# Performance work log

Measured on AMD Instinct MI355X. Metric: run time of the kernel, lower is better.

Reference implementation:

```python
import jax
import jax.numpy as jnp
from jax import lax

D_MODEL = 1024
BATCH = 4
SEQ = 8192
DEPTH = 2

CTX_LEN = 256
GRID_W = 64
N_BRANCH = 3
BRANCH_W = 512
MLA_HEADS = 8
MLA_NOPE = 64
MLA_ROPE = 32
MLA_QK = MLA_NOPE + MLA_ROPE
MLA_V = BRANCH_W // MLA_HEADS
MLA_Q_LORA = 256
MLA_KV_LORA = 128
GLA_HEADS = 4
GLA_DK = (D_MODEL // 2) // GLA_HEADS
GLA_DV = BRANCH_W // GLA_HEADS
GLA_GATE_RANK = 16
GLA_GATE_NORMALIZER = 16.0
RET_HEADS = 4
RET_DK = BRANCH_W // RET_HEADS
RET_DV = BRANCH_W // RET_HEADS
D_FF = 2816
CONV_W = 3
CHUNK = 64
Q_BLOCK = 128
ROPE_THETA = 10000.0
RET_THETA = 10000.0
EPS = 1e-6
F32 = jnp.float32

IN_LAYOUT = (
    ('mla_q', MLA_Q_LORA),
    ('mla_kv', MLA_KV_LORA),
    ('mla_kr', MLA_ROPE),
    ('gla_q', GLA_HEADS * GLA_DK),
    ('gla_k', GLA_HEADS * GLA_DK),
    ('gla_v', GLA_HEADS * GLA_DV),
    ('gla_g', GLA_HEADS * GLA_DV),
    ('gla_rf', GLA_GATE_RANK),
    ('gla_rb', GLA_GATE_RANK),
    ('ret_q', RET_HEADS * RET_DK),
    ('ret_k', RET_HEADS * RET_DK),
    ('ret_v', RET_HEADS * RET_DV),
    ('ret_g', RET_HEADS * RET_DV),
    ('gate_mla', D_MODEL),
    ('gate_gla', D_MODEL),
    ('gate_ret', D_MODEL),
)
N_IN = sum(width for _, width in IN_LAYOUT)
CTX_SIDE = ('mla_kv', 'mla_kr', 'gla_k', 'gla_v', 'gla_rf', 'gla_rb', 'ret_k', 'ret_v')
QUERY_SIDE = ('mla_q', 'gla_q', 'gla_g', 'ret_q', 'ret_g', 'gate_mla', 'gate_gla', 'gate_ret')


def rms_norm(x, w=None):
    x32 = x.astype(F32)
    y = x32 * lax.rsqrt(jnp.mean(x32 * x32, axis=-1, keepdims=True) + EPS)
    if w is not None:
        y = y * w.astype(F32)
    return y.astype(x.dtype)


def modulate(x, shift, scale):
    return x * (1 + scale) + shift


def split_heads(t, n_heads):
    b, s, _ = t.shape
    return t.reshape(b, s, n_heads, -1).transpose(0, 2, 1, 3)


def merge_heads(t):
    b, h, s, d = t.shape
    return t.transpose(0, 2, 1, 3).reshape(b, s, h * d)


def in_proj(a, w, names):
    out, start = {}, 0
    for name, width in IN_LAYOUT:
        if name in names:
            out[name] = a @ w[:, start:start + width]
        start += width
    return out


def rope_tables(pos, dim, theta):
    inv = theta ** (-jnp.arange(dim // 2, dtype=F32) * 2.0 / dim)
    ang = pos.astype(F32)[:, None] * inv[None, :]
    return jnp.cos(ang), jnp.sin(ang)


def retention_tables(pos):
    inv = 1.0 / (RET_THETA ** jnp.linspace(0.0, 1.0, RET_DK // 2, dtype=F32))
    ang = pos.astype(F32)[:, None] * inv[None, :]
    return jnp.cos(ang), jnp.sin(ang)


def rotate_half(x, cos, sin):
    n = x.shape[-1] // 2
    x1, x2 = x[..., :n], x[..., n:]
    return jnp.concatenate([x1 * cos - x2 * sin, x1 * sin + x2 * cos], axis=-1).astype(x.dtype)


def axial_rope(x, tabs):
    cos_r, sin_r, cos_c, sin_c = tabs
    half = x.shape[-1] // 2
    return jnp.concatenate([rotate_half(x[..., :half], cos_r, sin_r),
                            rotate_half(x[..., half:], cos_c, sin_c)], axis=-1)


def mla_rope(t, tabs):
    if tabs is None:
        return t
    return jnp.concatenate([t[..., :MLA_NOPE], axial_rope(t[..., MLA_NOPE:], tabs)], axis=-1)


def mla_queries(cq, q_norm_a, w_qb, q_norm, tabs):
    q = split_heads(rms_norm(cq, q_norm_a) @ w_qb, MLA_HEADS)
    return mla_rope(rms_norm(q, q_norm), tabs)


def mla_keys_values(ckv, kr, kv_norm_a, w_kvb, k_norm, tabs):
    kv = split_heads(rms_norm(ckv, kv_norm_a) @ w_kvb, MLA_HEADS)
    b, h, t, _ = kv.shape
    k_rope = jnp.broadcast_to(kr[:, None], (b, h, t, MLA_ROPE))
    k = rms_norm(jnp.concatenate([kv[..., :MLA_NOPE], k_rope], axis=-1), k_norm)
    return mla_rope(k, tabs), kv[..., MLA_NOPE:]


def attend(q, k, v):
    s = jnp.einsum('bhqd,bhkd->bhqk', q, k, preferred_element_type=F32) * (MLA_QK ** -0.5)
    p = jax.nn.softmax(s, axis=-1).astype(v.dtype)
    return jnp.einsum('bhqk,bhkd->bhqd', p, v)


def blocked_attend(q, k, v):
    b, h, s, d = q.shape
    qb = jnp.moveaxis(q.reshape(b, h, s // Q_BLOCK, Q_BLOCK, d), 2, 0)
    ob = lax.map(lambda qi: attend(qi, k, v), qb)
    return jnp.moveaxis(ob, 0, 2).reshape(b, h, s, v.shape[-1])


def chunk_mask(inclusive):
    idx = jnp.arange(CHUNK)
    return idx[:, None] >= idx[None, :] if inclusive else idx[:, None] > idx[None, :]


def gla_chunk_scan(q, k, v, log_a, s0, inclusive):
    b_, h, t, dk = k.shape
    dv = v.shape[-1]
    n = t // CHUNK
    kc = k.reshape(b_, h, n, CHUNK, dk).astype(F32)
    vc = v.reshape(b_, h, n, CHUNK, dv).astype(F32)
    cum = jnp.cumsum(log_a.reshape(b_, h, n, CHUNK, dk).astype(F32), axis=3)
    cum_last = cum[:, :, :, -1]
    inc = jnp.einsum('bhnjd,bhnjv->bhndv', kc * jnp.exp(cum_last[:, :, :, None] - cum), vc)

    def step(s, xs):
        decay, u = xs
        return decay[..., None] * s + u, s

    s_final, s_start = lax.scan(step, s0, (jnp.moveaxis(jnp.exp(cum_last), 2, 0), jnp.moveaxis(inc, 2, 0)))
    if q is None:
        return None, s_final
    s_start = jnp.moveaxis(s_start, 0, 2)
    q_dec = q.reshape(b_, h, n, CHUNK, dk).astype(F32) * jnp.exp(cum)
    att = jnp.einsum('bhnid,bhnjd->bhnij', q_dec, kc * jnp.exp(-cum))
    att = jnp.where(chunk_mask(inclusive), att, 0.0)
    o = jnp.einsum('bhnij,bhnjv->bhniv', att, vc) + jnp.einsum('bhnid,bhndv->bhniv', q_dec, s_start)
    return o.reshape(b_, h, t, dv).astype(v.dtype), s_final


def ret_chunk_scan(q, k, v, log_g, s0, inclusive):
    b_, h, t, dk = k.shape
    dv = v.shape[-1]
    n = t // CHUNK
    idx = jnp.arange(CHUNK, dtype=F32)
    lg = log_g.astype(F32)
    kc = k.reshape(b_, h, n, CHUNK, dk).astype(F32)
    vc = v.reshape(b_, h, n, CHUNK, dv).astype(F32)
    zeta = jnp.exp((CHUNK - 1 - idx)[None, :] * lg[:, None])
    inc = jnp.einsum('bhnjd,bhnjv->bhndv', kc * zeta[None, :, None, :, None], vc)
    g_chunk = jnp.exp(CHUNK * lg)[None, :, None, None]

    def step(s, u):
        return g_chunk * s + u, s

    s_final, s_start = lax.scan(step, s0, jnp.moveaxis(inc, 2, 0))
    if q is None:
        return None, s_final
    s_start = jnp.moveaxis(s_start, 0, 2)
    mask = chunk_mask(inclusive)
    rel = jnp.where(mask, idx[:, None] - idx[None, :], 0.0)
    dmat = jnp.where(mask[None], jnp.exp(rel[None] * lg[:, None, None]), 0.0)
    xi = jnp.exp((idx + 1.0)[None, :] * lg[:, None])
    qc = q.reshape(b_, h, n, CHUNK, dk).astype(F32)
    att = jnp.einsum('bhnid,bhnjd->bhnij', qc, kc) * dmat[None, :, None]
    o = (jnp.einsum('bhnij,bhnjv->bhniv', att, vc)
         + jnp.einsum('bhnid,bhndv->bhniv', qc, s_start) * xi[None, :, None, :, None])
    return o.reshape(b_, h, t, dv).astype(v.dtype), s_final


def scan_both_directions(chunk_fn, q, k, v, dec_f, dec_b, s_f, s_b, per_token_decay):
    rev = lambda t: None if t is None else jnp.flip(t, axis=2)
    o_f, s_f = chunk_fn(q, k, v, dec_f, s_f, True)
    o_b, s_b = chunk_fn(rev(q), rev(k), rev(v), rev(dec_b) if per_token_decay else dec_b, s_b, False)
    o = None if q is None else o_f + rev(o_b)
    return o, s_f, s_b


def gla_log_decay(r, w2, b):
    return jax.nn.log_sigmoid((r @ w2 + b).astype(F32)) / GLA_GATE_NORMALIZER


def gated_head_norm(o, g, w):
    return merge_heads(rms_norm(o, w)).astype(g.dtype) * jax.nn.silu(g)


def gated_merge(ys, gs, b_gate, w_branch, w_out):
    out = None
    for n in range(N_BRANCH):
        term = jax.nn.sigmoid(gs[n] + b_gate[n]) * (ys[n] @ w_branch[n])
        out = term if out is None else out + term
    return out @ w_out


def token_mixers(a, ac, need_ctx, lat_tabs, ret_lat_tabs, ret_ctx_tabs, w_in, b_gate,
                 mla_q_norm_a, mla_w_qb, mla_kv_norm_a, mla_w_kvb, mla_q_norm, mla_k_norm,
                 gla_w_gk2, gla_b_gk, gla_o_norm, ret_decay, w_branch, w_out):
    bsz = a.shape[0]
    p = in_proj(a, w_in, CTX_SIDE + QUERY_SIDE)
    pc = in_proj(ac, w_in, CTX_SIDE + QUERY_SIDE if need_ctx else CTX_SIDE)

    k_c, v_c = mla_keys_values(pc['mla_kv'], pc['mla_kr'], mla_kv_norm_a, mla_w_kvb, mla_k_norm, None)
    k_l, v_l = mla_keys_values(p['mla_kv'], p['mla_kr'], mla_kv_norm_a, mla_w_kvb, mla_k_norm, lat_tabs)
    q_l = mla_queries(p['mla_q'], mla_q_norm_a, mla_w_qb, mla_q_norm, lat_tabs)
    y_mla = merge_heads(blocked_attend(q_l, jnp.concatenate([k_c, k_l], axis=2),
                                       jnp.concatenate([v_c, v_l], axis=2)))

    def gla_inputs(z, with_q):
        q = split_heads(z['gla_q'], GLA_HEADS) * (GLA_DK ** -0.5) if with_q else None
        k = split_heads(z['gla_k'], GLA_HEADS)
        v = split_heads(z['gla_v'], GLA_HEADS)
        la_f = split_heads(gla_log_decay(z['gla_rf'], gla_w_gk2[0], gla_b_gk[0]), GLA_HEADS)
        la_b = split_heads(gla_log_decay(z['gla_rb'], gla_w_gk2[1], gla_b_gk[1]), GLA_HEADS)
        return q, k, v, la_f, la_b

    zg = jnp.zeros((bsz, GLA_HEADS, GLA_DK, GLA_DV), F32)
    o_gc, sg_f, sg_b = scan_both_directions(gla_chunk_scan, *gla_inputs(pc, need_ctx), zg, zg, True)
    o_gl, _, _ = scan_both_directions(gla_chunk_scan, *gla_inputs(p, True), sg_f, sg_b, True)
    y_gla = gated_head_norm(o_gl, p['gla_g'], gla_o_norm)

    log_g = -jnp.exp(ret_decay.astype(F32))

    def ret_inputs(z, tabs, with_q):
        q = rotate_half(split_heads(z['ret_q'], RET_HEADS), *tabs) if with_q else None
        k = rotate_half(split_heads(z['ret_k'], RET_HEADS), *tabs) * (RET_DK ** -0.5)
        v = split_heads(z['ret_v'], RET_HEADS)
        return q, k, v

    zr = jnp.zeros((bsz, RET_HEADS, RET_DK, RET_DV), F32)
    o_rc, sr_f, sr_b = scan_both_directions(ret_chunk_scan, *ret_inputs(pc, ret_ctx_tabs, need_ctx),
                                            log_g[0], log_g[1], zr, zr, False)
    o_rl, _, _ = scan_both_directions(ret_chunk_scan, *ret_inputs(p, ret_lat_tabs, True),
                                      log_g[0], log_g[1], sr_f, sr_b, False)
    y_ret = gated_head_norm(o_rl, p['ret_g'], None)

    y = gated_merge((y_mla, y_gla, y_ret), (p['gate_mla'], p['gate_gla'], p['gate_ret']),
                    b_gate, w_branch, w_out)
    if not need_ctx:
        return y, None
    q_c = mla_queries(pc['mla_q'], mla_q_norm_a, mla_w_qb, mla_q_norm, None)
    y_c = gated_merge((merge_heads(attend(q_c, k_c, v_c)),
                       gated_head_norm(o_gc, pc['gla_g'], gla_o_norm),
                       gated_head_norm(o_rc, pc['ret_g'], None)),
                      (pc['gate_mla'], pc['gate_gla'], pc['gate_ret']), b_gate, w_branch, w_out)
    return y, y_c

# ... rest of the reference not shown
```

## Files before the change

### kernel.hip

```cpp
#include <hip/hip_runtime.h>
#include <hip/hip_bf16.h>
#include <hip/hip_cooperative_groups.h>
#include <cstdio>
#include <cstdint>
namespace cg = cooperative_groups;
#define DI __device__ __forceinline__
#define LAS __attribute__((address_space(3)))
namespace pg8 {
#define PG8_LAS __attribute__((address_space(3)))
typedef unsigned short bf16_t;
typedef short bf16x8 __attribute__((ext_vector_type(8)));
typedef float f32x4 __attribute__((ext_vector_type(4)));
typedef unsigned u32x4 __attribute__((ext_vector_type(4)));
constexpr int BM = 256, BK = 64, HALF = 128, HTB = HALF * BK * 2  , STAGE_BYTES = 8 * HTB, NXCD = 8, WGM = 8;

__host__ __device__ __forceinline__ int lds_byte(int r, int c) { const int st = (r >> 4) * 2 + (c >> 5), rr = r & 15, cc = c & 31, ob = rr * 64 + cc * 2; return st * 1024 + (ob ^ (((ob >> 9) & 1) << 5)); }
__host__ __device__ __forceinline__ void stage_rc(int b, int& R, int& C) { const int st = b / 1024, sb = b % 1024, swz = sb ^ (((sb >> 9) & 1) << 5); R = (st >> 1) * 16 + swz / 64; C = (st & 1) * 32 + (swz % 64) / 2; }
__host__ __device__ __forceinline__ int perm32(int rho) { const int n = rho >> 4, i = rho & 15; return 8 * (i >> 2) + 4 * n + (i & 3); }

struct Unit { int pm, pn; };
struct Gemm { const bf16_t* A; const bf16_t* Bt; int M, N, K, lda; };

struct StaticOrder {
    int nM, nN, nwg, G, c;
// ... 116 lines not shown
    if constexpr (!ALIGN_EPI) { if (wr == 0) PG8_BAR; }
    PG8_BAR;
    if constexpr (Epi::AFTER_DRAIN) { E.fused(acc, cur, wr, wc, fr, fq, lds, wid, lane); S.done(cur); }
#undef PG8_SA
#undef PG8_SB
#undef PG8_STAGE
#undef PG8_LDA
#undef PG8_LDB
#undef PG8_MMA
#undef PG8_WAIT_V
#undef PG8_WAIT_L
#undef PG8_BAR
#undef PG8_SCHED
}
}

typedef unsigned short bf16_t;
typedef short bf16x8 __attribute__((ext_vector_type(8)));
typedef short s16x4 __attribute__((ext_vector_type(4)));
typedef float f32x4 __attribute__((ext_vector_type(4)));
typedef float f32x2 __attribute__((ext_vector_type(2)));
typedef float f32x16 __attribute__((ext_vector_type(16)));
typedef unsigned u32x4 __attribute__((ext_vector_type(4)));
typedef unsigned u32x2 __attribute__((ext_vector_type(2)));

constexpr int DM = 1024, NB = 4, SEQ = 8192, CTX = 256, TL = NB * SEQ, TC = NB * CTX, TA = TL + TC;
constexpr int DFF = 2816, NIN = 7616;
constexpr float EPS = 1e-6f;
constexpr int NTHREADS = 512, NWAVES = 8;

constexpr size_t al256(size_t x) { return (x + 255) / 256 * 256; }
constexpr size_t WS_MOD = 0;
constexpr size_t WS_PAR = al256(WS_MOD + (size_t)2 * 5 * 6144 * 4);
constexpr size_t WS_BAR = al256(WS_PAR + (size_t)1024 * 256);
constexpr size_t WS_ROPE = al256(WS_BAR + (size_t)3456 * 4);
constexpr size_t WS_ROT = al256(WS_ROPE + (size_t)192 * 8 * 8);
constexpr size_t WS_HC  = al256(WS_ROT + (size_t)8448 * 64 * 8);
constexpr size_t WS_WT  = al256(WS_HC + (size_t)TC * DM * 4);
constexpr size_t WT_IN = 0, WT_QB = WT_IN + (size_t)7680 * 1024, WT_KVB = WT_QB + (size_t)768 * 256, WT_BR = WT_KVB + (size_t)1024 * 128,
                 WT_OUT = WT_BR + (size_t)3 * 1024 * 512, WT_MIX_END = WT_OUT + (size_t)1024 * 1024;
constexpr size_t WT_F1 = 0, WT_F2 = (size_t)5632 * 1024, WT_FFN_END = WT_F2 + (size_t)1024 * 2816;
constexpr size_t WT_ELEMS = WT_MIX_END > WT_FFN_END ? WT_MIX_END : WT_FFN_END;
constexpr size_t WS_A   = al256(WS_WT + WT_ELEMS * 2);
constexpr size_t WS_SM  = al256(WS_A + (size_t)TA * 1024 * 2);
constexpr size_t WS_Q   = al256(WS_SM + (size_t)TA * 512 * 2);
constexpr size_t WS_R4  = al256(WS_Q + (size_t)TA * 768 * 2);
constexpr size_t WS_K   = WS_R4;
constexpr size_t WS_V   = al256(WS_K + (size_t)TA * 768 * 2);
constexpr size_t WS_OF  = al256(WS_R4 + (size_t)TA * 3072 * 2);
constexpr size_t WS_OB  = al256(WS_OF + (size_t)TA * 1024 * 2);
constexpr size_t WS_END_MIX = al256(WS_OB + (size_t)TA * 1024 * 2);
constexpr size_t WS_G   = WS_SM;
constexpr size_t WS_U   = al256(WS_G + (size_t)TA * DFF * 2);
constexpr size_t WS_END_FFN = al256(WS_U + (size_t)TA * DFF * 2);
constexpr size_t WS_NEED = WS_END_MIX > WS_END_FFN ? WS_END_MIX : WS_END_FFN;
static_assert(WS_V + (size_t)TA * 512 * 2 <= WS_OF, "K/V overlay must fit in R4");

constexpr int LDS_BYTES = 148 * 1024;
constexpr int LDS_BARW = LDS_BYTES - 16;

struct Params { const float* in[26]; float* out; unsigned char* ws; int ph_lo, ph_hi; };
enum { I_X = 0, I_C, I_CTX, I_CCTX, I_WADA, I_BADA, I_N1W, I_N2W, I_WIN, I_BGATE, I_QNA, I_WQB, I_KVNA, I_WKVB, I_QN, I_KN, I_GK2, I_BGK, I_GON, I_RDEC, I_WBR, I_WOUT, I_WF1, I_WDW, I_BDW, I_WF2 };

DI float bflo(unsigned w) { return __uint_as_float(w << 16); }
DI float bfhi(unsigned w) { return __uint_as_float(w & 0xffff0000u); }
DI float bf2f(bf16_t x) { return __uint_as_float((unsigned)x << 16); }
DI unsigned pk2(float lo, float hi) { unsigned r; asm volatile("v_cvt_pk_bf16_f32 %0, %1, %2" : "=v"(r) : "v"(lo), "v"(hi)); return r; }
DI bf16_t f2bf(float x) { return (bf16_t)(pk2(x, 0.f) & 0xffffu); }
DI float wave_sum(float v) {
#pragma unroll
    for (int o = 1; o < 64; o <<= 1) v += __shfl_xor(v, o);
    return v;
}
DI float sigmoidf_(float x) { return 1.f / (1.f + __expf(-x)); }
DI void unpack8(u32x4 w, float* f) { f[0] = bflo(w.x); f[1] = bfhi(w.x); f[2] = bflo(w.y); f[3] = bfhi(w.y); f[4] = bflo(w.z); f[5] = bfhi(w.z); f[6] = bflo(w.w); f[7] = bfhi(w.w); }
DI u32x4 pack8(const float* f) { u32x4 w; w.x = pk2(f[0], f[1]); w.y = pk2(f[2], f[3]); w.z = pk2(f[4], f[5]); w.w = pk2(f[6], f[7]); return w; }

DI void rowinfo(int m, int& b, int& pos, int& isctx) {
    if (m < TL) { b = m >> 13; pos = m & 8191; isctx = 0; } else { const int j = m - TL; b = j >> 8; pos = j & 255; isctx = 1; }
}

DI void phase_prologue(const Params& P, LAS unsigned char* lds) {
    const int tid = threadIdx.x, wave = tid >> 6, lane = tid & 63;
    LAS float* cond = (LAS float*)lds;
    LAS float* part = cond + 5 * 1024;
    const float* c = P.in[I_C]; const float* cc = P.in[I_CCTX];
    for (int i = tid; i < 5 * 1024; i += NTHREADS) { const int r = i >> 10, k = i & 1023; const float v = r < 4 ? c[r * 1024 + k] : cc[k]; cond[i] = v / (1.f + expf(-v)); }
    __syncthreads();
    float* MOD = (float*)(P.ws + WS_MOD);
    for (int item = blockIdx.x; item < 192; item += gridDim.x) {
        const int l = item / 96, j0 = (item % 96) * 64;
        const float* W = P.in[I_WADA] + (size_t)l * 1024 * 6144 + j0 + lane;
        float a0 = 0.f, a1 = 0.f, a2 = 0.f, a3 = 0.f, a4 = 0.f;
        for (int k = wave * 128; k < wave * 128 + 128; ++k) {
            const float w = W[(size_t)k * 6144];
            a0 += cond[k] * w; a1 += cond[1024 + k] * w; a2 += cond[2048 + k] * w; a3 += cond[3072 + k] * w; a4 += cond[4096 + k] * w;
        }
        part[(wave * 5 + 0) * 64 + lane] = a0; part[(wave * 5 + 1) * 64 + lane] = a1; part[(wave * 5 + 2) * 64 + lane] = a2;
        part[(wave * 5 + 3) * 64 + lane] = a3; part[(wave * 5 + 4) * 64 + lane] = a4;
        __syncthreads();
        if (tid < 320) { const int r = tid >> 6; float s = 0.f;
            for (int w = 0; w < 8; ++w) s += part[(w * 5 + r) * 64 + lane];
            MOD[(size_t)(l * 5 + r) * 6144 + j0 + lane] = s + P.in[I_BADA][l * 6144 + j0 + lane]; }
        __syncthreads();
    }
    { f32x2* ROPE = (f32x2*)(P.ws + WS_ROPE);
      for (int i = blockIdx.x * NTHREADS + tid; i < 192 * 8; i += gridDim.x * NTHREADS) { const int p = i >> 3, f = i & 7; const float pos = (float)(p < 128 ? p : p - 128);
          const float inv = powf(10000.0f, -(float)f * 0.125f); float s, co; sincosf(pos * inv, &s, &co); ROPE[i] = (f32x2){co, s}; } }
    f32x2* ROT = (f32x2*)(P.ws + WS_ROT);
    for (int i = blockIdx.x * NTHREADS + tid; i < 8448 * 64; i += gridDim.x * NTHREADS) {
        const int pos = i >> 6, j = i & 63;
        const float inv = 1.0f / powf(10000.0f, (float)j / 63.0f);
        const float ang = (float)pos * inv; float s, co; sincosf(ang, &s, &co);
        ROT[i] = (f32x2){co, s};
    }
}

DI int wmap(int id, int n) {
    switch (id) {
    case 1: if (n < 416) return n; if (n < 448) return 2464 + (n - 416); return -1;
    case 2: { if (n < 1536) return 416 + n;
              if (n < 2560) { const int base = n < 2048 ? 2496 : 3008; const int j = (n - 1536) & 511; const int hh = j >> 7, v = j & 127, g = v >> 3, e = v & 7;
                              const int d = e < 4 ? 4 * g + e : 64 + 4 * g + (e - 4); return base + hh * 128 + d; }
              return 3520 + (n - 2560); }
    case 3: if (n < 512) return 1952 + n; if (n < 1024) return 4032 + (n - 512); return 4544 + (n - 1024);
    case 4: if (n < 512) return (n >> 6) * 96 + (n & 63); { const int j = n - 512; return (j >> 5) * 96 + 64 + (j & 31); }
    case 5: if (n < 512) return (n >> 6) * 128 + (n & 63); { const int j = n - 512; return (j >> 6) * 128 + 64 + (j & 63); }
    default: return n;
    }
}
struct TJob { const float* W; int K, Nsrc; bf16_t* WT; int ndst, map_id; const float* kscale; };
DI void transpose_job(const TJob& J, LAS float* scr, int gw, int ngw, int lane) {
    const int nblk = J.ndst / 32, nitems = (J.K / 64) * nblk;
    for (int item = gw; item < nitems; item += ngw) {
        const int kb = item / nblk, nb = item % nblk, k0 = 64 * kb, n0 = 32 * nb;
        const int src = wmap(J.map_id, n0 + (lane & 31));
#pragma unroll 8
        for (int i = 0; i < 32; ++i) { const int kk = 2 * i + (lane >> 5);
            float v = 0.f; if (src >= 0) { v = J.W[(size_t)(k0 + kk) * J.Nsrc + src]; if (J.kscale) v *= J.kscale[k0 + kk]; }
            scr[kk * 33 + (lane & 31)] = v; }
        asm volatile("s_waitcnt lgkmcnt(0)" ::: "memory");
        const int c = lane & 7;
#pragma unroll
        for (int j = 0; j < 4; ++j) { const int n = (lane >> 3) + 8 * j; const LAS float* s = scr + (8 * c) * 33 + n;
            u32x4 o; o.x = pk2(s[0 * 33], s[1 * 33]); o.y = pk2(s[2 * 33], s[3 * 33]); o.z = pk2(s[4 * 33], s[5 * 33]); o.w = pk2(s[6 * 33], s[7 * 33]);
            *(u32x4*)(J.WT + (size_t)(n0 + n) * J.K + k0 + 8 * c) = o; }
        asm volatile("s_waitcnt lgkmcnt(0)" ::: "memory");
    }
}
DI void phase_wconv_mixer(const Params& P, int l, LAS unsigned char* lds) {
    const int tid = threadIdx.x, wave = tid >> 6, lane = tid & 63, gw = blockIdx.x * NWAVES + wave, ngw = gridDim.x * NWAVES;
    LAS float* scr = (LAS float*)lds + wave * (64 * 33);
    bf16_t* WT = (bf16_t*)(P.ws + WS_WT);
    const float* win = P.in[I_WIN] + (size_t)l * 1024 * NIN;
    TJob j;
    j = TJob{win, 1024, NIN, WT + WT_IN, 512, 1, nullptr}; transpose_job(j, scr, gw, ngw, lane);
    j = TJob{win, 1024, NIN, WT + WT_IN + (size_t)512 * 1024, 3072, 2, nullptr}; transpose_job(j, scr, gw, ngw, lane);
    j = TJob{win, 1024, NIN, WT + WT_IN + (size_t)3584 * 1024, 4096, 3, nullptr}; transpose_job(j, scr, gw, ngw, lane);
    j = TJob{P.in[I_WQB] + (size_t)l * 256 * 768, 256, 768, WT + WT_QB, 768, 4, P.in[I_QNA] + l * 256}; transpose_job(j, scr, gw, ngw, lane);
    j = TJob{P.in[I_WKVB] + (size_t)l * 128 * 1024, 128, 1024, WT + WT_KVB, 1024, 5, P.in[I_KVNA] + l * 128}; transpose_job(j, scr, gw, ngw, lane);
    for (int n = 0; n < 3; ++n) { j = TJob{P.in[I_WBR] + ((size_t)l * 3 + n) * 512 * 1024, 512, 1024, WT + WT_BR + (size_t)n * 1024 * 512, 1024, 0, nullptr}; transpose_job(j, scr, gw, ngw, lane); }
    j = TJob{P.in[I_WOUT] + (size_t)l * 1024 * 1024, 1024, 1024, WT + WT_OUT, 1024, 0, nullptr}; transpose_job(j, scr, gw, ngw, lane);
}
DI void phase_wconv_ffn(const Params& P, int l, LAS unsigned char* lds) {
    const int tid = threadIdx.x, wave = tid >> 6, lane = tid & 63, gw = blockIdx.x * NWAVES + wave, ngw = gridDim.x * NWAVES;
    LAS float* scr = (LAS float*)lds + wave * (64 * 33);
    bf16_t* WT = (bf16_t*)(P.ws + WS_WT);
    TJob j;
    j = TJob{P.in[I_WF1] + (size_t)l * 1024 * 5632, 1024, 5632, WT + WT_F1, 5632, 0, nullptr}; transpose_job(j, scr, gw, ngw, lane);
    j = TJob{P.in[I_WF2] + (size_t)l * 2816 * 1024, 2816, 1024, WT + WT_F2, 1024, 0, nullptr}; transpose_job(j, scr, gw, ngw, lane);
}

DI void phase_norm(const float* __restrict__ hl, const float* __restrict__ hc, const float* __restrict__ nw, const float* __restrict__ MODl, int ishift, int iscale, bf16_t* __restrict__ A, int nrows) {
    const int tid = threadIdx.x, wave = tid >> 6, lane = tid & 63, gw = blockIdx.x * NWAVES + wave, ngw = gridDim.x * NWAVES;
    f32x4 nx[4];
#define NLOAD(dst, m_) do { const float* xr_ = (m_) >= TL ? hc + (size_t)((m_) - TL) * DM : hl + (size_t)(m_) * DM; \
        _Pragma("unroll") for (int j = 0; j < 4; ++j) dst[j] = *(const f32x4*)(xr_ + 4 * lane + 256 * j); } while (0)
    if (gw < nrows) NLOAD(nx, gw);
    for (int m = gw; m < nrows; m += ngw) {
        f32x4 v[4];
#pragma unroll
        for (int j = 0; j < 4; ++j) v[j] = nx[j];
        if (m + ngw < nrows) NLOAD(nx, m + ngw);
        int b, pos, isctx; rowinfo(m, b, pos, isctx);
        const float* mod = MODl + (size_t)(isctx ? 4 : b) * 6144;
        float ss = 0.f;
#pragma unroll
        for (int j = 0; j < 4; ++j) ss += (v[j].x * v[j].x + v[j].y * v[j].y) + (v[j].z * v[j].z + v[j].w * v[j].w);
        const float rstd = rsqrtf(wave_sum(ss) * (1.f / DM) + EPS);
#pragma unroll
        for (int j = 0; j < 4; ++j) { const int c = 4 * lane + 256 * j;
            const f32x4 w = *(const f32x4*)(nw + c), sh = *(const f32x4*)(mod + ishift * 1024 + c), sc = *(const f32x4*)(mod + iscale * 1024 + c);
            const f32x4 y = v[j] * rstd * w * (sc + 1.f) + sh;
            u32x2 o; o.x = pk2(y.x, y.y); o.y = pk2(y.z, y.w);
            *(u32x2*)(A + (size_t)m * DM + c) = o; }
    }
#undef NLOAD
}
#include <cstdlib>
#include <vector>

#define XB_TMO      128
#define XB_XCNT(j)  (256  + 64 * (j))
#define XB_XSUB(j)  (1280 + 64 * (j))
#define XB_XGEN(j)  (2304 + 64 * (j))
#define XB_TOP      3328
#define XB_TOPGEN   3392
#define XCD_BAR_WORDS 3456
#define XB_SPIN_CAP (1u << 18)

__device__ __forceinline__ unsigned xb_ld(unsigned* p)              { return __hip_atomic_load(p, __ATOMIC_RELAXED, __HIP_MEMORY_SCOPE_AGENT); }
__device__ __forceinline__ unsigned xb_add(unsigned* p, unsigned v) { return __hip_atomic_fetch_add(p, v, __ATOMIC_RELAXED, __HIP_MEMORY_SCOPE_AGENT); }
__device__ __forceinline__ unsigned xb_xcc_id() { return (unsigned)__builtin_amdgcn_s_getreg((3 << 11) | 20) & 0xFu; }
#define XB_SPIN(cond, bar) do { unsigned _sp = 0; while (cond) { __builtin_amdgcn_s_sleep(1); \
    if ((++_sp & 255u) == 0u) { if (xb_ld(&(bar)[XB_TMO])) break; if (_sp > XB_SPIN_CAP) { atomicAdd(&(bar)[XB_TMO], 1u); break; } } } } while (0)

struct XcdBarrier {
    unsigned* bar; unsigned x;
    volatile LAS unsigned* st;
};

__device__ __forceinline__ XcdBarrier xcd_barrier_post(unsigned* bar, volatile LAS unsigned* st) {
// ... 69 lines not shown
                int b, pos, isctx; rowinfo(row, b, pos, isctx);
                const int sp = isctx ? pos : CTX + pos;
                const int g = ((col - 1536) & 127) >> 3;
                const f32x2* rot = (const f32x2*)fa + (size_t)sp * 64 + 4 * g;
                const float sc = col >= 2048 ? QS : 1.f;
#pragma unroll
                for (int e = 0; e < 4; ++e) { const f32x2 cs = rot[e]; const float x1 = f[e], x2 = f[4 + e];
                    f[e] = (x1 * cs.x - x2 * cs.y) * sc; f[4 + e] = (x1 * cs.y + x2 * cs.x) * sc; }
            }
            *(u32x4*)(O0 + (size_t)row * 3072 + col) = pack8(f);
        } else if (MODE == EM_GATES) {
            if (col < 1024) {
                bf16_t* p = O1 + (size_t)row * 1024 + col; float on[8]; unpack8(*(const u32x4*)p, on);
#pragma unroll
                for (int i = 0; i < 8; ++i) f[i] = on[i] * f[i] * sigmoidf_(f[i]);
                *(u32x4*)p = pack8(f);
            } else {
                const int cc = col - 1024; const f32x4 b0 = *(const f32x4*)(fa + cc), b1 = *(const f32x4*)(fa + cc + 4);
                const float bb[8] = {b0[0], b0[1], b0[2], b0[3], b1[0], b1[1], b1[2], b1[3]};
#pragma unroll
                for (int i = 0; i < 8; ++i) f[i] = sigmoidf_(f[i] + bb[i]);
                *(u32x4*)(O0 + (size_t)row * 3072 + cc) = pack8(f);
            }
        } else if (MODE == EM_BRANCH) {
            float g[8]; unpack8(*(const u32x4*)(Gsrc + (size_t)row * 3072 + col), g);
            bf16_t* p = O0 + (size_t)row * 1024 + col;
            if (ipar > 0) { float pr[8]; unpack8(*(const u32x4*)p, pr);
#pragma unroll
                for (int i = 0; i < 8; ++i) f[i] = pr[i] + g[i] * f[i]; }
            else {
#pragma unroll
                for (int i = 0; i < 8; ++i) f[i] = g[i] * f[i]; }
            *(u32x4*)p = pack8(f);
        } else if (MODE == EM_RES) {
            int b, pos, isctx; rowinfo(row, b, pos, isctx);
            const float* hi_ = isctx ? hin_c + (size_t)(row - TL) * DM : hin_l + (size_t)row * DM;
            float* ho_ = isctx ? hout_c + (size_t)(row - TL) * DM : hout_l + (size_t)row * DM;
            const float* mod = fa + (size_t)(isctx ? 4 : b) * 6144 + ipar * 1024 + col;
            const f32x4 m0 = *(const f32x4*)mod, m1 = *(const f32x4*)(mod + 4);
            const f32x4 h0 = *(const f32x4*)(hi_ + col), h1 = *(const f32x4*)(hi_ + col + 4);
            *(f32x4*)(ho_ + col) = h0 + m0 * v0; *(f32x4*)(ho_ + col + 4) = h1 + m1 * v1;
        }
    }
    DI void operator()(const pg8::f32x4 (&acc)[2][2][4][2], const pg8::Unit& u, int wr, int wc, int fr, int fq) const {
#pragma unroll
        for (int ai = 0; ai < 2; ++ai)
#pragma unroll
            for (int m = 0; m < 4; ++m) { const int row = u.pm * 256 + ai * 128 + wr * 64 + m * 16 + fr;
#pragma unroll
                for (int bj = 0; bj < 2; ++bj) { const int col = u.pn * 256 + bj * 128 + wc * 32 + 8 * fq;
                    emit(row, col, acc[ai][bj][m][0], acc[ai][bj][m][1]); } }
    }
};
template <int MODE>
DI void run_gemm(LAS unsigned char* lds, const bf16_t* A, int lda, const bf16_t* Bt, int M, int N, int K, const Epi<MODE>& E) {
    int Kop = K; if (K < 512) asm volatile("" : "+s"(Kop));
    pg8::Gemm g{A, Bt, M, N, Kop, lda}; pg8::StaticOrder S; S.init(M, N, (int)gridDim.x, (int)blockIdx.x);
    pg8::gemm_phase<Epi<MODE>, pg8::StaticOrder, true, true>((PG8_LAS unsigned char*)lds, g, S, E);
}

DI void phase_qkpost(const Params& P, int l) {
    const int tid = threadIdx.x, wave = tid >> 6, lane = tid & 63, gw = blockIdx.x * NWAVES + wave, ngw = gridDim.x * NWAVES;
    const bf16_t* __restrict__ SM = (const bf16_t*)(P.ws + WS_SM); bf16_t* __restrict__ Q = (bf16_t*)(P.ws + WS_Q); bf16_t* __restrict__ K = (bf16_t*)(P.ws + WS_K); bf16_t* __restrict__ V = (bf16_t*)(P.ws + WS_V);
    const f32x2* __restrict__ ROPE = (const f32x2*)(P.ws + WS_ROPE);
    const float* qn = P.in[I_QN] + l * 96; const float* kn = P.in[I_KN] + l * 96;
    const int s = lane & 7, h = lane >> 3;
    float qnw[12], knw[12];
#pragma unroll
    for (int i = 0; i < 8; ++i) { qnw[i] = qn[8 * s + i]; knw[i] = kn[8 * s + i]; }
#pragma unroll
    for (int i = 0; i < 4; ++i) { qnw[8 + i] = qn[64 + 4 * s + i]; knw[8 + i] = kn[64 + 4 * s + i]; }
    const bool second = (s & 2) != 0;
    u32x2 n_cq, n_kr, n_qr; unsigned n_ckv; u32x4 n_qn, n_kn, n_v;
#define QLOAD(m_) do { const bf16_t* sm_ = SM + (size_t)(m_) * 512; n_cq = *(const u32x2*)(sm_ + 4 * lane); n_ckv = *(const unsigned*)(sm_ + 256 + 2 * lane); n_kr = *(const u32x2*)(sm_ + 384 + 4 * s); \
        n_qn = *(const u32x4*)(Q + (size_t)(m_) * 768 + 64 * h + 8 * s); n_qr = *(const u32x2*)(Q + (size_t)(m_) * 768 + 512 + 32 * h + 4 * s); \
        n_kn = *(const u32x4*)(K + (size_t)(m_) * 768 + 64 * h + 8 * s); n_v = *(const u32x4*)(V + (size_t)(m_) * 512 + 8 * lane); } while (0)
    if (gw < TA) QLOAD(gw);
    for (int m = gw; m < TA; m += ngw) {
        const u32x2 cq = n_cq, krr = n_kr, qrr = n_qr; const unsigned ckv = n_ckv; const u32x4 qnn = n_qn, knn = n_kn, vraw = n_v;
        if (m + ngw < TA) QLOAD(m + ngw);
        int b, pos, isctx; rowinfo(m, b, pos, isctx);
        float a0 = bflo(cq.x), a1 = bfhi(cq.x), a2 = bflo(cq.y), a3 = bfhi(cq.y), c0 = bflo(ckv), c1 = bfhi(ckv);
        const float s_q = rsqrtf(wave_sum(a0 * a0 + a1 * a1 + a2 * a2 + a3 * a3) * (1.f / 256.f) + EPS);
        const float s_kv = rsqrtf(wave_sum(c0 * c0 + c1 * c1) * (1.f / 128.f) + EPS);
        float cs[4], sn[4];
        if (!isctx) { const f32x2* rp = ROPE + ((s < 4) ? (pos >> 6) : 128 + (pos & 63)) * 8 + 4 * (s & 1);
#pragma unroll
            for (int e = 0; e < 4; ++e) { const f32x2 t = rp[e]; cs[e] = t.x; sn[e] = t.y; } }
        else {
#pragma unroll
            for (int e = 0; e < 4; ++e) { cs[e] = 1.f; sn[e] = 0.f; } }
        {
            bf16_t* qp = Q + (size_t)m * 768;
            float z[12]; unpack8(qnn, z);
            z[8] = bflo(qrr.x); z[9] = bfhi(qrr.x); z[10] = bflo(qrr.y); z[11] = bfhi(qrr.y);
            float ss = 0.f;
#pragma unroll
            for (int i = 0; i < 12; ++i) { z[i] *= s_q; ss += z[i] * z[i]; }
            ss += __shfl_xor(ss, 1); ss += __shfl_xor(ss, 2); ss += __shfl_xor(ss, 4);
            const float r = rsqrtf(ss * (1.f / 96.f) + EPS);
#pragma unroll
            for (int i = 0; i < 12; ++i) z[i] *= r * qnw[i];
#pragma unroll
            for (int e = 0; e < 4; ++e) { const float mine = z[8 + e], other = __shfl_xor(mine, 2);
                z[8 + e] = second ? (other * sn[e] + mine * cs[e]) : (mine * cs[e] - other * sn[e]); }
            *(u32x4*)(qp + 64 * h + 8 * s) = pack8(z);
            u32x2 o; o.x = pk2(z[8], z[9]); o.y = pk2(z[10], z[11]); *(u32x2*)(qp + 512 + 32 * h + 4 * s) = o;
        }
        {
            bf16_t* kp = K + (size_t)m * 768;
            float z[12]; unpack8(knn, z);
// ... 401 lines not shown
            if (pass == 2) {
                SC_BAR();
                { const int ti = wid >> 2, vj = wid & 3;
#pragma unroll
                  for (int kk = 0; kk < 4; ++kk) { const bf16x8 a = *(const bf16x8*)(lds + PM + (32 * ti + r32v) * 144 + (16 * kk + 8 * hiv) * 2), bb = *(const bf16x8*)(lds + VT + (32 * vj + r32v) * 144 + (16 * kk + 8 * hiv) * 2);
                      oacc = SMFMA(a, bb, oacc); }
                  const int rb = ROWBASE(n);
#pragma unroll
                  for (int r = 0; r < 16; ++r) { const int i = 32 * ti + crow(r, hiv), row = rb + (dir ? 63 - i : i);
                      Od[(size_t)row * 1024 + ocol + 32 * vj + r32v] = f2bf(oacc[r]); } }
#pragma unroll
                for (int r = 0; r < 16; ++r) { const int cr = (r & 3) + 8 * (r >> 2); char* stb = lds + ST + (32 * vt + 4 * hiv) * 272 + (32 * dt0 + r32v) * 2;
                    *(bf16_t*)(stb + cr * 272) = f2bf(S0[r]); *(bf16_t*)(stb + cr * 272 + 64) = f2bf(S1[r]); }
            }
        }
        if (pass == 1) {
            bf16_t* U = UST + (size_t)(scan * 3 + seg) * 16384;
#pragma unroll
            for (int r = 0; r < 16; ++r) { const int v = 32 * vt + crow(r, hi);
                U[v * 128 + 32 * dt0 + r32] = f2bf(S0[r]); U[v * 128 + 32 * (dt0 + 1) + r32] = f2bf(S1[r]); }
            if (pti == 0 && hi == 0) DLG[(size_t)(scan * 3 + seg) * 128 + pd] = clsum;
        }
#undef ROWBASE
#undef SC_LOADQK
#undef SC_LOADV
#undef SC_STOREQK
    }
    __syncthreads();
}

constexpr int PH_PER_LAYER = 16, N_PHASES = 1 + 2 * PH_PER_LAYER;
#ifndef PHEN
#define PHEN(q) 1
#endif
#ifdef PROBE_GEMM
#define REPG for (int rep_ = 0; rep_ < 2; ++rep_)
#else
#define REPG
#endif
#ifdef PROBE_EW
#define REPE for (int rep_ = 0; rep_ < 2; ++rep_)
#else
#define REPE
#endif
#define PH(k) if (lo <= (k) && (k) < hi && ((k) == lo || (xcd_barrier(xbar), true)))
template <int l>
DI void layer_program(const Params& P, int lo, int hi, LAS unsigned char* lds, unsigned char* lds_raw, const XcdBarrier& xbar) {
    constexpr int base = 1 + PH_PER_LAYER * l;
    constexpr int Mlat = (l == 0) ? TA : TL;
#define WSP(T, off) ((T*)(P.ws + (off)))
#define MODL (WSP(const float, WS_MOD) + (size_t)l * 5 * 6144)
#define HIN_L ((l == 0) ? P.in[I_X] : (const float*)P.out)
#define HIN_C ((l == 0) ? P.in[I_CTX] : WSP(const float, WS_HC))
    PH(base + 0) if (PHEN(0)) REPE { phase_norm(HIN_L, HIN_C, P.in[I_N1W] + l * DM, MODL, 0, 1, WSP(bf16_t, WS_A), TA); phase_wconv_mixer(P, l, lds); }
    PH(base + 1) if (PHEN(1)) REPG { Epi<EM_PLAIN> E{}; E.O0 = WSP(bf16_t, WS_SM); E.ld0 = 512; run_gemm<EM_PLAIN>(lds, WSP(bf16_t, WS_A), 1024, WSP(bf16_t, WS_WT) + WT_IN, TA, 512, 1024, E); }
    PH(base + 2) if (PHEN(2)) REPG { { Epi<EM_PLAIN> E{}; E.O0 = WSP(bf16_t, WS_Q); E.ld0 = 768; run_gemm<EM_PLAIN>(lds, WSP(bf16_t, WS_SM), 512, WSP(bf16_t, WS_WT) + WT_QB, TA, 768, 256, E); }
                  { Epi<EM_KV> E2{}; E2.O0 = WSP(bf16_t, WS_K); E2.O1 = WSP(bf16_t, WS_V); run_gemm<EM_KV>(lds, WSP(bf16_t, WS_SM) + 256, 512, WSP(bf16_t, WS_WT) + WT_KVB, TA, 1024, 128, E2); } }
    PH(base + 3) if (PHEN(3)) phase_qkpost(P, l);
    PH(base + 4) if (PHEN(4)) {
#ifdef PROBE_ATTN
        phase_attention(P, l, (char*)lds_raw, WSP(bf16_t, WS_OF), 1024);
#endif
        phase_attention(P, l, (char*)lds_raw, WSP(bf16_t, WS_Q), 768); }
    PH(base + 5) if (PHEN(5)) REPG { Epi<EM_BIG> E{}; E.O0 = WSP(bf16_t, WS_R4); E.fa = WSP(const float, WS_ROT); run_gemm<EM_BIG>(lds, WSP(bf16_t, WS_A), 1024, WSP(bf16_t, WS_WT) + WT_IN + (size_t)512 * 1024, TA, 3072, 1024, E); }
    PH(base + 6) if (PHEN(6)) phase_scan(P, l, (char*)lds_raw, 1);
    PH(base + 7) if (PHEN(6)) phase_scan(P, l, (char*)lds_raw, 2);
    PH(base + 8) if (PHEN(7)) phase_scanpost(P, l, Mlat);
    PH(base + 9) if (PHEN(8)) { Epi<EM_GATES> E{}; E.O0 = WSP(bf16_t, WS_R4); E.O1 = WSP(bf16_t, WS_OF); E.fa = P.in[I_BGATE] + (size_t)l * 3072; run_gemm<EM_GATES>(lds, WSP(bf16_t, WS_A), 1024, WSP(bf16_t, WS_WT) + WT_IN + (size_t)3584 * 1024, Mlat, 4096, 1024, E); }
    PH(base + 10) if (PHEN(9)) REPG {
        { Epi<EM_BRANCH> E{}; E.O0 = WSP(bf16_t, WS_OB); E.Gsrc = WSP(bf16_t, WS_R4); E.ipar = 0; run_gemm<EM_BRANCH>(lds, WSP(bf16_t, WS_Q), 768, WSP(bf16_t, WS_WT) + WT_BR, Mlat, 1024, 512, E); }
        { Epi<EM_BRANCH> E{}; E.O0 = WSP(bf16_t, WS_OB); E.Gsrc = WSP(bf16_t, WS_R4) + 1024; E.ipar = 1; run_gemm<EM_BRANCH>(lds, WSP(bf16_t, WS_OF), 1024, WSP(bf16_t, WS_WT) + WT_BR + (size_t)1024 * 512, Mlat, 1024, 512, E); }
        { Epi<EM_BRANCH> E{}; E.O0 = WSP(bf16_t, WS_OB); E.Gsrc = WSP(bf16_t, WS_R4) + 2048; E.ipar = 2; run_gemm<EM_BRANCH>(lds, WSP(bf16_t, WS_OF) + 512, 1024, WSP(bf16_t, WS_WT) + WT_BR + (size_t)2048 * 512, Mlat, 1024, 512, E); } }
    PH(base + 11) if (PHEN(10)) { Epi<EM_RES> E{}; E.fa = MODL; E.ipar = 2; E.hin_l = HIN_L; E.hin_c = HIN_C; E.hout_l = P.out; E.hout_c = WSP(float, WS_HC);
                   run_gemm<EM_RES>(lds, WSP(bf16_t, WS_OB), 1024, WSP(bf16_t, WS_WT) + WT_OUT, Mlat, 1024, 1024, E); }
    PH(base + 12) if (PHEN(11)) REPE { phase_norm(P.out, WSP(const float, WS_HC), P.in[I_N2W] + l * DM, MODL, 3, 4, WSP(bf16_t, WS_A), Mlat); phase_wconv_ffn(P, l, lds); }
    PH(base + 13) if (PHEN(12)) REPG { Epi<EM_FFNIN> E{}; E.O0 = WSP(bf16_t, WS_G); E.O1 = WSP(bf16_t, WS_U); run_gemm<EM_FFNIN>(lds, WSP(bf16_t, WS_A), 1024, WSP(bf16_t, WS_WT) + WT_F1, Mlat, 5632, 1024, E); }
    PH(base + 14) if (PHEN(13)) phase_conv(P, l, Mlat);
    PH(base + 15) if (PHEN(14)) { Epi<EM_RES> E{}; E.fa = MODL; E.ipar = 5; E.hin_l = P.out; E.hin_c = WSP(const float, WS_HC); E.hout_l = P.out; E.hout_c = WSP(float, WS_HC);
                   run_gemm<EM_RES>(lds, WSP(bf16_t, WS_U), DFF, WSP(bf16_t, WS_WT) + WT_F2, Mlat, 1024, DFF, E); }
}
__global__ void __launch_bounds__(NTHREADS, 2) fwd_kernel(Params P) {
    extern __shared__ __attribute__((aligned(16))) unsigned char lds_raw[];
    LAS unsigned char* lds = (LAS unsigned char*)lds_raw;
    cg::grid_group grid = cg::this_grid();
    const int lo = P.ph_lo, hi = P.ph_hi;
    Params* G = (Params*)(P.ws + WS_PAR + (size_t)blockIdx.x * 256);
    if (threadIdx.x == 0) {
#pragma unroll
        for (int i = 0; i < 26; ++i) G->in[i] = P.in[i];
        G->out = P.out; G->ws = P.ws; G->ph_lo = lo; G->ph_hi = hi;
    }
    __syncthreads();
    asm volatile("" ::: "memory");
    const Params& Q = *G;
    if (threadIdx.x < 4) ((LAS unsigned*)(lds + LDS_BARW))[threadIdx.x] = 0u;
    __syncthreads();
    const XcdBarrier xbar = xcd_barrier_post((unsigned*)(P.ws + WS_BAR), (volatile LAS unsigned*)(lds + LDS_BARW));
    if (lo < 0) grid.sync();
    PH(0) REPE phase_prologue(Q, lds);
    layer_program<0>(Q, lo, hi, lds, lds_raw, xbar);
    layer_program<1>(Q, lo, hi, lds, lds_raw, xbar);
#ifdef PROBE_SYNC
    for (int i = 0; i < 20; ++i) xcd_barrier(xbar);
#endif
}

#ifndef N_LAUNCH_MODE
#define N_LAUNCH_MODE 1
#endif
extern "C" void kernel_launch(void* const* d_in, const int* in_sizes, int n_in, void* d_out, int out_size, void* d_ws, size_t ws_size, hipStream_t stream) {
    static int grid_blocks = 0;
    if (!grid_blocks) {
        if (n_in != 26 || ws_size < WS_NEED) { fprintf(stderr, "kernel_launch: bad inputs (n_in %d, ws %zu < %zu)\n", n_in, ws_size, (size_t)WS_NEED); return; }
        if (hipFuncSetAttribute((const void*)fwd_kernel, hipFuncAttributeMaxDynamicSharedMemorySize, LDS_BYTES) != hipSuccess) { fprintf(stderr, "kernel_launch: hipFuncSetAttribute failed\n"); return; }
        int dev = 0, cus = 0, per_cu = 0;
        hipGetDevice(&dev);
        hipDeviceGetAttribute(&cus, hipDeviceAttributeMultiprocessorCount, dev);
        hipOccupancyMaxActiveBlocksPerMultiprocessor(&per_cu, fwd_kernel, NTHREADS, LDS_BYTES);
        if (per_cu < 1) { fprintf(stderr, "kernel_launch: occupancy query returned %d\n", per_cu); return; }
        grid_blocks = cus * 1;
    }
    Params p{};
    for (int i = 0; i < 26; ++i) p.in[i] = (const float*)d_in[i];
    p.out = (float*)d_out; p.ws = (unsigned char*)d_ws;
#if N_LAUNCH_MODE == 1
    p.ph_lo = 0; p.ph_hi = N_PHASES;
    if (hipMemsetAsync((unsigned char*)d_ws + WS_BAR, 0, XCD_BAR_WORDS * 4, stream) != hipSuccess) { fprintf(stderr, "kernel_launch: memset of the barrier words failed\n"); return; }
    void* args[] = {&p};
    hipError_t e = hipLaunchCooperativeKernel((const void*)fwd_kernel, dim3(grid_blocks), dim3(NTHREADS), args, LDS_BYTES, stream);
    if (e != hipSuccess) fprintf(stderr, "cooperative launch failed: %s (grid %d)\n", hipGetErrorString(e), grid_blocks);
#else
    for (int ph = 0; ph < N_PHASES; ++ph) {
        p.ph_lo = ph; p.ph_hi = ph + 1;
        hipLaunchKernelGGL(fwd_kernel, dim3(grid_blocks), dim3(NTHREADS), LDS_BYTES, stream, p);
    }
#endif
}
```

Measured before the change: 6.968 ms.

## Fuse depthwise conv and gelu gating into FFN-in GEMM epilogue with halo fixup

The FFN input GEMM's weight columns are reordered so each 256-wide N tile holds matching gate and up channels. Its epilogue then applies the width-3 depthwise convolution across rows using DPP lane rotations and LDS for cross-wave neighbours, and writes the gated activation directly. Tile-boundary rows are stored to a halo buffer and fixed up in a small extra phase, which removes the separate conv pass and the G/U round trip through memory. Smaller side changes unroll the adaLN prologue loop, batch loads in the weight transpose, and move the layer-0 mixer weight conversion into the prologue phase.

New measurement: 6.559 ms. 1.06x faster.

```diff
diff --git a/kernel.hip b/kernel.hip
--- a/kernel.hip
+++ b/kernel.hip
@@ -192,7 +192,7 @@
 constexpr size_t WS_END_MIX = al256(WS_OB + (size_t)TA * 1024 * 2);
 constexpr size_t WS_G   = WS_SM;
 constexpr size_t WS_U   = al256(WS_G + (size_t)TA * DFF * 2);
-constexpr size_t WS_END_FFN = al256(WS_U + (size_t)TA * DFF * 2);
+constexpr size_t WS_END_FFN = al256(WS_U + (size_t)132 * 6 * DFF * 4);
 constexpr size_t WS_NEED = WS_END_MIX > WS_END_FFN ? WS_END_MIX : WS_END_FFN;
 static_assert(WS_V + (size_t)TA * 512 * 2 <= WS_OF, "K/V overlay must fit in R4");
 
@@ -232,6 +232,7 @@
         const int l = item / 96, j0 = (item % 96) * 64;
         const float* W = P.in[I_WADA] + (size_t)l * 1024 * 6144 + j0 + lane;
         float a0 = 0.f, a1 = 0.f, a2 = 0.f, a3 = 0.f, a4 = 0.f;
+#pragma unroll 16
         for (int k = wave * 128; k < wave * 128 + 128; ++k) {
             const float w = W[(size_t)k * 6144];
             a0 += cond[k] * w; a1 += cond[1024 + k] * w; a2 += cond[2048 + k] * w; a3 += cond[3072 + k] * w; a4 += cond[4096 + k] * w;
@@ -266,6 +267,7 @@
     case 3: if (n < 512) return 1952 + n; if (n < 1024) return 4032 + (n - 512); return 4544 + (n - 1024);
     case 4: if (n < 512) return (n >> 6) * 96 + (n & 63); { const int j = n - 512; return (j >> 5) * 96 + 64 + (j & 31); }
     case 5: if (n < 512) return (n >> 6) * 128 + (n & 63); { const int j = n - 512; return (j >> 6) * 128 + 64 + (j & 63); }
+    case 6: { const int pn = n >> 8, bj = (n >> 7) & 1, j = n & 127; return bj * 2816 + 128 * pn + j; }
     default: return n;
     }
 }
@@ -275,10 +277,14 @@
     for (int item = gw; item < nitems; item += ngw) {
         const int kb = item / nblk, nb = item % nblk, k0 = 64 * kb, n0 = 32 * nb;
         const int src = wmap(J.map_id, n0 + (lane & 31));
-#pragma unroll 8
-        for (int i = 0; i < 32; ++i) { const int kk = 2 * i + (lane >> 5);
-            float v = 0.f; if (src >= 0) { v = J.W[(size_t)(k0 + kk) * J.Nsrc + src]; if (J.kscale) v *= J.kscale[k0 + kk]; }
-            scr[kk * 33 + (lane & 31)] = v; }
+        float tv[32];
+#pragma unroll
+        for (int i = 0; i < 32; ++i) { const int kk = 2 * i + (lane >> 5); tv[i] = src >= 0 ? J.W[(size_t)(k0 + kk) * J.Nsrc + src] : 0.f; }
+        if (J.kscale) {
+#pragma unroll
+            for (int i = 0; i < 32; ++i) tv[i] *= J.kscale[k0 + 2 * i + (lane >> 5)]; }
+#pragma unroll
+        for (int i = 0; i < 32; ++i) scr[(2 * i + (lane >> 5)) * 33 + (lane & 31)] = tv[i];
         asm volatile("s_waitcnt lgkmcnt(0)" ::: "memory");
         const int c = lane & 7;
 #pragma unroll
@@ -307,7 +313,7 @@
     LAS float* scr = (LAS float*)lds + wave * (64 * 33);
     bf16_t* WT = (bf16_t*)(P.ws + WS_WT);
     TJob j;
-    j = TJob{P.in[I_WF1] + (size_t)l * 1024 * 5632, 1024, 5632, WT + WT_F1, 5632, 0, nullptr}; transpose_job(j, scr, gw, ngw, lane);
+    j = TJob{P.in[I_WF1] + (size_t)l * 1024 * 5632, 1024, 5632, WT + WT_F1, 5632, 6, nullptr}; transpose_job(j, scr, gw, ngw, lane);
     j = TJob{P.in[I_WF2] + (size_t)l * 2816 * 1024, 2816, 1024, WT + WT_F2, 1024, 0, nullptr}; transpose_job(j, scr, gw, ngw, lane);
 }
 
@@ -483,11 +489,87 @@
                     emit(row, col, acc[ai][bj][m][0], acc[ai][bj][m][1]); } }
     }
 };
+
+DI float dpp_ror1(float x) { return __int_as_float(__builtin_amdgcn_update_dpp(0, __float_as_int(x), 0x121, 0xf, 0xf, false)); }
+DI float dpp_ror15(float x) { return __int_as_float(__builtin_amdgcn_update_dpp(0, __float_as_int(x), 0x12F, 0xf, 0xf, false)); }
+DI float gelu_gate(float x, float u) { const float t2 = 1.5957691216057308f * (x + 0.044715f * x * x * x); return x / (1.f + __expf(-t2)) * u; }
+struct EpiFfnConv {
+    static constexpr bool PERM = true, AFTER_DRAIN = false;
+    bf16_t* ACT; float* HALO; const float* wdw; const float* bdw; LAS float* X;
+    DI void operator()(const pg8::f32x4 (&acc)[2][2][4][2], const pg8::Unit& u, int wr, int wc, int fr, int fq) const {
+        const int ch = 128 * u.pn + 32 * wc + 8 * fq, xc = 32 * wc + 8 * fq;
+        float w0[8], w1[8], w2[8], bb[8];
+#pragma unroll
+        for (int k = 0; k < 8; ++k) { w0[k] = wdw[ch + k]; w1[k] = wdw[DFF + ch + k]; w2[k] = wdw[2 * DFF + ch + k]; bb[k] = bdw[ch + k]; }
+#pragma unroll
+        for (int ai = 0; ai < 2; ++ai) {
+            if (fr == 0) {
+#pragma unroll
+                for (int k = 0; k < 8; ++k) X[((ai * 2 + wr) * 2 + 0) * 128 + xc + k] = acc[ai][0][0][k >> 2][k & 3]; }
+            if (fr == 15) {
+#pragma unroll
+                for (int k = 0; k < 8; ++k) X[((ai * 2 + wr) * 2 + 1) * 128 + xc + k] = acc[ai][0][3][k >> 2][k & 3]; }
+        }
+        asm volatile("s_waitcnt lgkmcnt(0)" ::: "memory"); __builtin_amdgcn_s_barrier(); asm volatile("" ::: "memory");
+        const bool first_tile_row_is_seq_start = (u.pm >= TL / 256) || ((u.pm & 31) == 0);
+        const bool last_tile_row_is_seq_end = (u.pm >= TL / 256) || ((u.pm & 31) == 31);
+#pragma unroll
+        for (int ai = 0; ai < 2; ++ai) {
+            float top[8], bot[8];
+            { const int tsel = wr == 1 ? ((ai * 2 + 0) * 2 + 1) : ((0 * 2 + 1) * 2 + 1);
+              const bool tval = (wr == 1) || (ai == 1);
+              const int bsel = wr == 0 ? ((ai * 2 + 1) * 2 + 0) : ((1 * 2 + 0) * 2 + 0);
+              const bool bval = (wr == 0) || (ai == 0);
+#pragma unroll
+              for (int k = 0; k < 8; ++k) { top[k] = tval ? X[tsel * 128 + xc + k] : 0.f; bot[k] = bval ? X[bsel * 128 + xc + k] : 0.f; } }
+#pragma unroll
+            for (int m = 0; m < 4; ++m) {
+                const int row = u.pm * 256 + ai * 128 + wr * 64 + m * 16 + fr;
+                float o[8], xs[8];
+#pragma unroll
+                for (int k = 0; k < 8; ++k) {
+                    const float g = acc[ai][0][m][k >> 2][k & 3], up = acc[ai][1][m][k >> 2][k & 3];
+                    const float pa = dpp_ror1(g);
+                    const float pb = m > 0 ? dpp_ror1(acc[ai][0][m > 0 ? m - 1 : 0][k >> 2][k & 3]) : top[k];
+                    const float na = dpp_ror15(g);
+                    const float nb = m < 3 ? dpp_ror15(acc[ai][0][m < 3 ? m + 1 : 3][k >> 2][k & 3]) : bot[k];
+                    const float gp = fr > 0 ? pa : pb, gn = fr < 15 ? na : nb;
+                    const float x = w0[k] * gp + w1[k] * g + w2[k] * gn + bb[k];
+                    xs[k] = x; o[k] = gelu_gate(x, up);
+                }
+                *(u32x4*)(ACT + (size_t)row * DFF + ch) = pack8(o);
+                if (ai == 0 && m == 0 && wr == 0 && fr == 0 && !first_tile_row_is_seq_start) { float* h = HALO + ((size_t)u.pm * 6 + 0) * DFF + ch;
+#pragma unroll
+                    for (int k = 0; k < 8; ++k) { h[k] = acc[0][0][0][k >> 2][k & 3]; h[DFF + k] = xs[k]; h[2 * DFF + k] = acc[0][1][0][k >> 2][k & 3]; } }
+                if (ai == 1 && m == 3 && wr == 1 && fr == 15 && !last_tile_row_is_seq_end) { float* h = HALO + ((size_t)u.pm * 6 + 3) * DFF + ch;
+#pragma unroll
+                    for (int k = 0; k < 8; ++k) { h[k] = acc[1][0][3][k >> 2][k & 3]; h[DFF + k] = xs[k]; h[2 * DFF + k] = acc[1][1][3][k >> 2][k & 3]; } }
+            }
+        }
+    }
+};
+DI void phase_convfix(const Params& P, int l) {
+    bf16_t* ACT = (bf16_t*)(P.ws + WS_G); const float* HALO = (const float*)(P.ws + WS_U);
+    const float* wdw = P.in[I_WDW] + (size_t)l * 3 * DFF; const float* bdw = P.in[I_BDW] + (size_t)l * DFF; (void)bdw;
+    const int total = 127 * DFF;
+    for (int i = blockIdx.x * NTHREADS + threadIdx.x; i < total; i += gridDim.x * NTHREADS) {
+        const int pm = i / DFF, c = i - pm * DFF;
+        if ((pm & 31) == 31) continue;
+        const float* hl = HALO + ((size_t)pm * 6 + 3) * DFF + c; const float* hf = HALO + ((size_t)(pm + 1) * 6 + 0) * DFF + c;
+        const float g_last = hl[0], x_last = hl[DFF], u_last = hl[2 * DFF], g_first = hf[0], x_first = hf[DFF], u_first = hf[2 * DFF];
+        ACT[(size_t)(pm * 256 + 255) * DFF + c] = f2bf(gelu_gate(x_last + wdw[2 * DFF + c] * g_first, u_last));
+        ACT[(size_t)(pm * 256 + 256) * DFF + c] = f2bf(gelu_gate(x_first + wdw[c] * g_last, u_first));
+    }
+}
 template <int MODE>
 DI void run_gemm(LAS unsigned char* lds, const bf16_t* A, int lda, const bf16_t* Bt, int M, int N, int K, const Epi<MODE>& E) {
     int Kop = K; if (K < 512) asm volatile("" : "+s"(Kop));
     pg8::Gemm g{A, Bt, M, N, Kop, lda}; pg8::StaticOrder S; S.init(M, N, (int)gridDim.x, (int)blockIdx.x);
     pg8::gemm_phase<Epi<MODE>, pg8::StaticOrder, true, true>((PG8_LAS unsigned char*)lds, g, S, E);
+}
+DI void run_gemm_ffnconv(LAS unsigned char* lds, const bf16_t* A, const bf16_t* Bt, int M, const EpiFfnConv& E) {
+    pg8::Gemm g{A, Bt, M, 5632, 1024, 1024}; pg8::StaticOrder S; S.init(M, 5632, (int)gridDim.x, (int)blockIdx.x);
+    pg8::gemm_phase<EpiFfnConv, pg8::StaticOrder, true, true>((PG8_LAS unsigned char*)lds, g, S, E);
 }
 
 DI void phase_qkpost(const Params& P, int l) {
@@ -995,7 +1077,7 @@
 #define MODL (WSP(const float, WS_MOD) + (size_t)l * 5 * 6144)
 #define HIN_L ((l == 0) ? P.in[I_X] : (const float*)P.out)
 #define HIN_C ((l == 0) ? P.in[I_CTX] : WSP(const float, WS_HC))
-    PH(base + 0) if (PHEN(0)) REPE { phase_norm(HIN_L, HIN_C, P.in[I_N1W] + l * DM, MODL, 0, 1, WSP(bf16_t, WS_A), TA); phase_wconv_mixer(P, l, lds); }
+    PH(base + 0) if (PHEN(0)) REPE { phase_norm(HIN_L, HIN_C, P.in[I_N1W] + l * DM, MODL, 0, 1, WSP(bf16_t, WS_A), TA); if (l > 0) phase_wconv_mixer(P, l, lds); }
     PH(base + 1) if (PHEN(1)) REPG { Epi<EM_PLAIN> E{}; E.O0 = WSP(bf16_t, WS_SM); E.ld0 = 512; run_gemm<EM_PLAIN>(lds, WSP(bf16_t, WS_A), 1024, WSP(bf16_t, WS_WT) + WT_IN, TA, 512, 1024, E); }
     PH(base + 2) if (PHEN(2)) REPG { { Epi<EM_PLAIN> E{}; E.O0 = WSP(bf16_t, WS_Q); E.ld0 = 768; run_gemm<EM_PLAIN>(lds, WSP(bf16_t, WS_SM), 512, WSP(bf16_t, WS_WT) + WT_QB, TA, 768, 256, E); }
                   { Epi<EM_KV> E2{}; E2.O0 = WSP(bf16_t, WS_K); E2.O1 = WSP(bf16_t, WS_V); run_gemm<EM_KV>(lds, WSP(bf16_t, WS_SM) + 256, 512, WSP(bf16_t, WS_WT) + WT_KVB, TA, 1024, 128, E2); } }
@@ -1017,10 +1099,11 @@
     PH(base + 11) if (PHEN(10)) { Epi<EM_RES> E{}; E.fa = MODL; E.ipar = 2; E.hin_l = HIN_L; E.hin_c = HIN_C; E.hout_l = P.out; E.hout_c = WSP(float, WS_HC);
                    run_gemm<EM_RES>(lds, WSP(bf16_t, WS_OB), 1024, WSP(bf16_t, WS_WT) + WT_OUT, Mlat, 1024, 1024, E); }
     PH(base + 12) if (PHEN(11)) REPE { phase_norm(P.out, WSP(const float, WS_HC), P.in[I_N2W] + l * DM, MODL, 3, 4, WSP(bf16_t, WS_A), Mlat); phase_wconv_ffn(P, l, lds); }
-    PH(base + 13) if (PHEN(12)) REPG { Epi<EM_FFNIN> E{}; E.O0 = WSP(bf16_t, WS_G); E.O1 = WSP(bf16_t, WS_U); run_gemm<EM_FFNIN>(lds, WSP(bf16_t, WS_A), 1024, WSP(bf16_t, WS_WT) + WT_F1, Mlat, 5632, 1024, E); }
-    PH(base + 14) if (PHEN(13)) phase_conv(P, l, Mlat);
+    PH(base + 13) if (PHEN(12)) { EpiFfnConv E{}; E.ACT = WSP(bf16_t, WS_G); E.HALO = WSP(float, WS_U); E.wdw = P.in[I_WDW] + (size_t)l * 3 * DFF; E.bdw = P.in[I_BDW] + (size_t)l * DFF; E.X = (LAS float*)(lds + 131072);
+                   run_gemm_ffnconv(lds, WSP(bf16_t, WS_A), WSP(bf16_t, WS_WT) + WT_F1, Mlat, E); }
+    PH(base + 14) if (PHEN(13)) phase_convfix(P, l);
     PH(base + 15) if (PHEN(14)) { Epi<EM_RES> E{}; E.fa = MODL; E.ipar = 5; E.hin_l = P.out; E.hin_c = WSP(const float, WS_HC); E.hout_l = P.out; E.hout_c = WSP(float, WS_HC);
-                   run_gemm<EM_RES>(lds, WSP(bf16_t, WS_U), DFF, WSP(bf16_t, WS_WT) + WT_F2, Mlat, 1024, DFF, E); }
+                   run_gemm<EM_RES>(lds, WSP(bf16_t, WS_G), DFF, WSP(bf16_t, WS_WT) + WT_F2, Mlat, 1024, DFF, E); }
 }
 __global__ void __launch_bounds__(NTHREADS, 2) fwd_kernel(Params P) {
     extern __shared__ __attribute__((aligned(16))) unsigned char lds_raw[];
@@ -1040,7 +1123,7 @@
     __syncthreads();
     const XcdBarrier xbar = xcd_barrier_post((unsigned*)(P.ws + WS_BAR), (volatile LAS unsigned*)(lds + LDS_BARW));
     if (lo < 0) grid.sync();
-    PH(0) REPE phase_prologue(Q, lds);
+    PH(0) REPE { phase_prologue(Q, lds); __syncthreads(); phase_wconv_mixer(Q, 0, lds); }
     layer_program<0>(Q, lo, hi, lds, lds_raw, xbar);
     layer_program<1>(Q, lo, hi, lds, lds_raw, xbar);
 #ifdef PROBE_SYNC
```
